# Performance work log

Hardware: AMD Instinct MI355X
Metric: run time of the kernel (lower is better)

## Reference

```python
"""Hybrid decoder layer: parallel sliding-window GQA (with attention sinks, QK-norm, NoPE) and an S5-style diagonal complex SSM branch, merged by per-channel sigmoid gates, followed by a dense SwiGLU FFN.

Inputs:  x (BATCH, SEQ, D_MODEL) float32 plus learned parameters (leading DEPTH axis on per-layer ones).
Output:  (BATCH, SEQ, D_MODEL); the 16 prepended meta tokens are dropped.
"""
import math
import jax, jax.numpy as jnp
from jax import lax
import numpy as np

D_MODEL = 1024
BATCH = 4
SEQ = 8192
DEPTH = 1

N_META = 16
HEAD_DIM = 64
N_Q_HEADS = 16
N_KV_HEADS = 4
GQA_GROUP = N_Q_HEADS // N_KV_HEADS
WINDOW = 128
SSM_WIDTH = D_MODEL
SSM_GROUP_CH = 16
SSM_GROUPS = SSM_WIDTH // SSM_GROUP_CH
SSM_STATE = 64
D_FF = -(-8 * D_MODEL // (3 * 256)) * 256
Q_W = N_Q_HEADS * HEAD_DIM
KV_W = N_KV_HEADS * HEAD_DIM
IN_COLS = Q_W + 2 * KV_W + SSM_WIDTH + 2 * D_MODEL
EPS = 1e-6
DT_MIN = 1e-3
DT_MAX = 1e-1


def rmsnorm(x, g):
    xf = x.astype(jnp.float32)
    xf = xf * lax.rsqrt(jnp.mean(xf * xf, axis=-1, keepdims=True) + EPS)
    return (xf * g.astype(jnp.float32)).astype(x.dtype)


def softmax_with_sink(s, sink):
    sink = sink.astype(jnp.float32)[:, :, None, None]
    m = jnp.maximum(jnp.max(s, axis=-1, keepdims=True), sink)
    e = jnp.exp(s - m)
    return e / (jnp.sum(e, axis=-1, keepdims=True) + jnp.exp(sink - m))


def sliding_window_attention(q, k, v, sinks):
    b, L = q.shape[0], q.shape[1]
    n_blk = (L - N_META) // WINDOW
    scale = HEAD_DIM ** -0.5
    sink = sinks.reshape(N_KV_HEADS, GQA_GROUP)
    qm = q[:, :N_META].reshape(b, N_META, N_KV_HEADS, GQA_GROUP, HEAD_DIM)
    km, vm = k[:, :N_META], v[:, :N_META]
    s_m = jnp.einsum('bqkrd,bskd->bkrqs', qm, km, preferred_element_type=jnp.float32) * scale
    causal = jnp.tril(jnp.ones((N_META, N_META), dtype=bool))
    s_m = jnp.where(causal, s_m, -jnp.inf)
    p_m = softmax_with_sink(s_m, sink).astype(v.dtype)
    o_m = jnp.einsum('bkrqs,bskd->bqkrd', p_m, vm).reshape(b, N_META, Q_W)
    qb = q[:, N_META:].reshape(b, n_blk, WINDOW, N_KV_HEADS, GQA_GROUP, HEAD_DIM)
    kb = k[:, N_META:].reshape(b, n_blk, WINDOW, N_KV_HEADS, HEAD_DIM)
    vb = v[:, N_META:].reshape(b, n_blk, WINDOW, N_KV_HEADS, HEAD_DIM)
    pad = ((0, 0), (1, 0), (0, 0), (0, 0), (0, 0))
    k_prev = jnp.pad(kb[:, :-1], pad)
    v_prev = jnp.pad(vb[:, :-1], pad)
    meta_shape = (b, n_blk, N_META, N_KV_HEADS, HEAD_DIM)
    k_win = jnp.concatenate([jnp.broadcast_to(km[:, None], meta_shape), k_prev, kb], axis=2)
    v_win = jnp.concatenate([jnp.broadcast_to(vm[:, None], meta_shape), v_prev, vb], axis=2)
    s = jnp.einsum('bnqkrd,bnskd->bnkrqs', qb, k_win, preferred_element_type=jnp.float32) * scale
    qi = jnp.arange(WINDOW)[:, None]
    kj = jnp.arange(WINDOW)[None, :]
    blk = jnp.arange(n_blk)[:, None, None]
    meta_vis = jnp.ones((n_blk, WINDOW, N_META), dtype=bool)
    prev_vis = (kj > qi)[None] & (blk > 0)
    cur_vis = jnp.broadcast_to((kj <= qi)[None], (n_blk, WINDOW, WINDOW))
    mask = jnp.concatenate([meta_vis, prev_vis, cur_vis], axis=-1)
    s = jnp.where(mask[None, :, None, None], s, -jnp.inf)
    p = softmax_with_sink(s, sink).astype(v.dtype)
    o_r = jnp.einsum('bnkrqs,bnskd->bnqkrd', p, v_win).reshape(b, n_blk * WINDOW, Q_W)
    return jnp.concatenate([o_m, o_r], axis=1)


def s5_ssm(u, lam_re, lam_im, log_dt, b_re, b_im, c_re, c_im, d_skip):
    bsz, L = u.shape[0], u.shape[1]
    uf = u.astype(jnp.float32)
    ug = uf.reshape(bsz, L, SSM_GROUPS, SSM_GROUP_CH)
    dt = jnp.exp(log_dt.astype(jnp.float32))[:, None]
    lr, li = lam_re.astype(jnp.float32), lam_im.astype(jnp.float32)
    mag = jnp.exp(lr * dt)
    ar, ai = mag * jnp.cos(li * dt), mag * jnp.sin(li * dt)
    den = lr * lr + li * li
    nr, ni = ar - 1.0, ai
    fr, fi = (nr * lr + ni * li) / den, (ni * lr - nr * li) / den
    br, bi = b_re.astype(jnp.float32), b_im.astype(jnp.float32)
    bbar_re = fr[..., None] * br - fi[..., None] * bi
    bbar_im = fr[..., None] * bi + fi[..., None] * br
    xr = jnp.einsum('gpc,blgc->blgp', bbar_re, ug)
    xi = jnp.einsum('gpc,blgc->blgp', bbar_im, ug)
    a_re = jnp.broadcast_to(ar[None, None], (1, L, SSM_GROUPS, SSM_STATE))
    a_im = jnp.broadcast_to(ai[None, None], (1, L, SSM_GROUPS, SSM_STATE))

    def combine(e1, e2):
        a1r, a1i, b1r, b1i = e1
        a2r, a2i, b2r, b2i = e2
        return (a1r * a2r - a1i * a2i,
                a1r * a2i + a1i * a2r,
                a2r * b1r - a2i * b1i + b2r,
                a2r * b1i + a2i * b1r + b2i)

    _, _, sr, si = lax.associative_scan(combine, (a_re, a_im, xr, xi), axis=1)
    y = (jnp.einsum('gcp,blgp->blgc', c_re.astype(jnp.float32), sr)
         - jnp.einsum('gcp,blgp->blgc', c_im.astype(jnp.float32), si))
    y = y.reshape(bsz, L, SSM_WIDTH) + d_skip.astype(jnp.float32) * uf
    return y


def setup_inputs(seed: int = 0) -> dict:
    key = jax.random.key(seed)
    ks = jax.random.split(key, 24)
    f32 = jnp.float32
    nrm = lambda k, shape, s: jax.random.normal(k, shape, f32) * s
    gain = lambda k, shape: 1.0 + 0.02 * jax.random.normal(k, shape, f32)
    n_idx = jnp.arange(SSM_STATE, dtype=f32)
    return {
        "x": nrm(ks[0], (BATCH, SEQ, D_MODEL), 1.0),
        "meta_tokens": nrm(ks[1], (N_META, D_MODEL), 1.0),
        "norm_mix": gain(ks[2], (DEPTH, D_MODEL)),
        "w_in": nrm(ks[3], (DEPTH, D_MODEL, IN_COLS), D_MODEL ** -0.5),
        "q_norm": gain(ks[4], (DEPTH, HEAD_DIM)),
        "k_norm": gain(ks[5], (DEPTH, HEAD_DIM)),
        "attn_sinks": nrm(ks[6], (DEPTH, N_Q_HEADS), 0.5),
        "lam_re": -0.5 + nrm(ks[7], (DEPTH, SSM_GROUPS, SSM_STATE), 0.01),
        "lam_im": math.pi * n_idx + nrm(ks[8], (DEPTH, SSM_GROUPS, SSM_STATE), 0.01),
        "log_dt": jax.random.uniform(ks[9], (DEPTH, SSM_GROUPS), f32, math.log(DT_MIN), math.log(DT_MAX)),
        "ssm_b_re": nrm(ks[10], (DEPTH, SSM_GROUPS, SSM_STATE, SSM_GROUP_CH), (2 * SSM_GROUP_CH) ** -0.5),
        "ssm_b_im": nrm(ks[11], (DEPTH, SSM_GROUPS, SSM_STATE, SSM_GROUP_CH), (2 * SSM_GROUP_CH) ** -0.5),
        "ssm_c_re": nrm(ks[12], (DEPTH, SSM_GROUPS, SSM_GROUP_CH, SSM_STATE), (2 * SSM_STATE) ** -0.5),
        "ssm_c_im": nrm(ks[13], (DEPTH, SSM_GROUPS, SSM_GROUP_CH, SSM_STATE), (2 * SSM_STATE) ** -0.5),
        "ssm_d": nrm(ks[14], (DEPTH, SSM_WIDTH), 1.0),
        "w_glu": nrm(ks[15], (DEPTH, SSM_WIDTH, 2 * D_MODEL), SSM_WIDTH ** -0.5),
        "attn_branch_norm": gain(ks[16], (DEPTH, D_MODEL)),
        "ssm_branch_norm": gain(ks[17], (DEPTH, D_MODEL)),
        "w_out": nrm(ks[18], (DEPTH, D_MODEL, D_MODEL), D_MODEL ** -0.5),
        "norm_ffn": gain(ks[19], (DEPTH, D_MODEL)),
        "w_ffn_in": nrm(ks[20], (DEPTH, D_MODEL, 2 * D_FF), D_MODEL ** -0.5),
        "w_ffn_out": nrm(ks[21], (DEPTH, D_FF, D_MODEL), D_FF ** -0.5),
    }


def reference(x, meta_tokens, norm_mix, w_in, q_norm, k_norm, attn_sinks, lam_re, lam_im, log_dt,
              ssm_b_re, ssm_b_im, ssm_c_re, ssm_c_im, ssm_d, w_glu, attn_branch_norm, ssm_branch_norm,
              w_out, norm_ffn, w_ffn_in, w_ffn_out):
    b = x.shape[0]
    meta = jnp.broadcast_to(meta_tokens.astype(x.dtype)[None], (b, N_META, D_MODEL))
    h = jnp.concatenate([meta, x], axis=1)
    L = h.shape[1]
    offs = np.cumsum([Q_W, KV_W, KV_W, SSM_WIDTH, D_MODEL]).tolist()
    for i in range(DEPTH):
        xn = rmsnorm(h, norm_mix[i])
        proj = xn @ w_in[i]
        q, k, v, u, g_att, g_ssm = jnp.split(proj, offs, axis=-1)
        q = rmsnorm(q.reshape(b, L, N_Q_HEADS, HEAD_DIM), q_norm[i])
        k = rmsnorm(k.reshape(b, L, N_KV_HEADS, HEAD_DIM), k_norm[i])
        v = v.reshape(b, L, N_KV_HEADS, HEAD_DIM)
        attn = sliding_window_attention(q, k, v, attn_sinks[i])
        y = s5_ssm(u, lam_re[i], lam_im[i], log_dt[i], ssm_b_re[i], ssm_b_im[i],
                   ssm_c_re[i], ssm_c_im[i], ssm_d[i])
        z = jax.nn.gelu(y).astype(h.dtype)
        za, zb = jnp.split(z @ w_glu[i], 2, axis=-1)
        ssm = za * jax.nn.sigmoid(zb)
        merged = (jax.nn.sigmoid(g_att) * rmsnorm(attn, attn_branch_norm[i])
                  + jax.nn.sigmoid(g_ssm) * rmsnorm(ssm, ssm_branch_norm[i]))
        h = h + merged @ w_out[i]
        hn = rmsnorm(h, norm_ffn[i])
        gate, up = jnp.split(hn @ w_ffn_in[i], 2, axis=-1)
        h = h + (jax.nn.silu(gate) * up) @ w_ffn_out[i]
    return h[:, N_META:]
```

## Files before the change

### kernel.hip

```cpp
#include <hip/hip_runtime.h>
#include <hip/hip_cooperative_groups.h>
#include <cstdio>
#include <cstdint>
namespace cg = cooperative_groups;
namespace pg8 {
#define PG8_LAS __attribute__((address_space(3)))
typedef unsigned short bf16_t;
typedef short bf16x8 __attribute__((ext_vector_type(8)));
typedef float f32x4 __attribute__((ext_vector_type(4)));
typedef unsigned u32x4 __attribute__((ext_vector_type(4)));
constexpr int BM = 256, BK = 64, HALF = 128, HTB = HALF * BK * 2  , STAGE_BYTES = 8 * HTB, NXCD = 8, WGM = 8;

__host__ __device__ __forceinline__ int lds_byte(int r, int c) { const int st = (r >> 4) * 2 + (c >> 5), rr = r & 15, cc = c & 31, ob = rr * 64 + cc * 2; return st * 1024 + (ob ^ (((ob >> 9) & 1) << 5)); }
__host__ __device__ __forceinline__ void stage_rc(int b, int& R, int& C) { const int st = b / 1024, sb = b % 1024, swz = sb ^ (((sb >> 9) & 1) << 5); R = (st >> 1) * 16 + swz / 64; C = (st & 1) * 32 + (swz % 64) / 2; }
__host__ __device__ __forceinline__ int perm32(int rho) { const int n = rho >> 4, i = rho & 15; return 8 * (i >> 2) + 4 * n + (i & 3); }

struct Unit { int pm, pn; };
struct Gemm { const bf16_t* A; const bf16_t* Bt; int M, N, K; };

struct StaticOrder {
    int nM, nN, nwg, G, c;
    __host__ __device__ void init(int M, int N, int G_, int c_) { nM = M / BM; nN = N / BM; nwg = nM * nN; G = G_; c = c_; }
    __host__ __device__ bool next(int i, Unit& u) const {
        const long L = (long)i * G + c; if (L >= nwg) return false;
// ... 178 lines not shown
constexpr int NTHREADS = 512, NWAVES = 8;
constexpr int LDS_BYTES = 147456;

constexpr size_t MiB = 1u << 20;
constexpr size_t WS_RSTDX = 0;
constexpr size_t WS_ROWSS = 256 * 1024;
constexpr size_t WS_ROWSA = 384 * 1024;
constexpr size_t WS_ROWSB = 800 * 1024;
constexpr size_t WS_ATAB = 512 * 1024;
constexpr size_t WS_ATAB2 = 512 * 1024 + 32768;
constexpr size_t WS_SMETA = 512 * 1024 + 65536;
constexpr size_t WS_BB = 1 * MiB;
constexpr size_t WS_CM = 1 * MiB + 262144;
constexpr size_t WS_WG = 7 * MiB;
constexpr int NQKVU = 2560;
constexpr size_t WS_W1 = 2 * MiB, WS_W2 = 11 * MiB, WS_W3 = 15 * MiB, WS_W4 = 17 * MiB, WS_W5 = 28 * MiB;
constexpr size_t WS_E = 34 * MiB;
constexpr size_t ROWBUF = (size_t)MROWS * DM * 2;
constexpr size_t WS_XB = 44 * MiB;
constexpr size_t WS_Q = 110 * MiB;
constexpr size_t WS_K = 175 * MiB, WS_V = 192 * MiB;
constexpr size_t WS_U = 209 * MiB;
constexpr size_t WS_GA = 274 * MiB, WS_GS = 339 * MiB;
constexpr size_t WS_ATT = 404 * MiB;
constexpr size_t WS_ACT = 110 * MiB;
constexpr size_t WS_END = 470 * MiB;
static_assert(WS_XB + ROWBUF <= WS_Q && WS_Q + ROWBUF <= WS_K && WS_U + ROWBUF <= WS_GA && WS_GA + ROWBUF <= WS_GS && WS_GS + ROWBUF <= WS_ATT && WS_ATT + ROWBUF <= WS_END, "ws map");
static_assert(WS_K + (size_t)MROWS * KVW * 2 <= WS_V && WS_V + (size_t)MROWS * KVW * 2 <= WS_U, "ws map kv");
static_assert(WS_ACT + (size_t)NTOK * DFF * 2 <= WS_GS, "act overlay");

__device__ __forceinline__ unsigned cvt_pk(float lo, float hi) { unsigned r; asm volatile("v_cvt_pk_bf16_f32 %0, %1, %2" : "=v"(r) : "v"(lo), "v"(hi)); return r; }
__device__ __forceinline__ float bf_lo(unsigned w) { return __uint_as_float(w << 16); }
__device__ __forceinline__ float bf_hi(unsigned w) { return __uint_as_float(w & 0xffff0000u); }
__device__ __forceinline__ float fast_sigmoid(float v) { return __builtin_amdgcn_rcpf(1.0f + __builtin_amdgcn_exp2f(-1.4426950408889634f * v)); }
__device__ __forceinline__ float wave_sum(float v) {
#pragma unroll
    for (int o = 1; o < 64; o <<= 1) v += __shfl_xor(v, o);
    return v;
}
#define LDS_WAIT() asm volatile("s_waitcnt lgkmcnt(0)" ::: "memory")

struct EpiProj {
    static constexpr bool PERM = true, AFTER_DRAIN = false;
    bf16 *Q, *K, *V, *U; const float* rstd;
    __device__ __forceinline__ void operator()(const pg8::f32x4 (&acc)[2][2][4][2], const pg8::Unit& u, int wr, int wc, int fr, int fq) const {
        const int pn = u.pn; bf16* base; int ld, ct;
        if (pn < 4) { base = Q; ld = DM; ct = pn; } else if (pn == 4) { base = K; ld = KVW; ct = 0; } else if (pn == 5) { base = V; ld = KVW; ct = 0; } else { base = U; ld = DM; ct = pn - 6; }
        const int row0 = u.pm * 256 + wr * 64 + fr, col0 = ct * 256 + wc * 32 + 8 * fq;
        float rsv[8];
#pragma unroll
        for (int q = 0; q < 8; ++q) rsv[q] = rstd[row0 + (q >> 2) * 128 + (q & 3) * 16];
        asm volatile("" : "+v"(rsv[0]), "+v"(rsv[1]), "+v"(rsv[2]), "+v"(rsv[3]), "+v"(rsv[4]), "+v"(rsv[5]), "+v"(rsv[6]), "+v"(rsv[7]));
#pragma unroll
        for (int ai = 0; ai < 2; ++ai)
#pragma unroll
            for (int m = 0; m < 4; ++m) { const int row = row0 + ai * 128 + m * 16; const float rs = rsv[ai * 4 + m]; bf16* rowp = base + (size_t)row * ld + col0;
#pragma unroll
                for (int bj = 0; bj < 2; ++bj) { pg8::f32x4 v0 = acc[ai][bj][m][0] * rs, v1 = acc[ai][bj][m][1] * rs;
                    u32x4 w; w.x = cvt_pk(v0[0], v0[1]); w.y = cvt_pk(v0[2], v0[3]); w.z = cvt_pk(v1[0], v1[1]); w.w = cvt_pk(v1[2], v1[3]);
                    *(u32x4*)(rowp + bj * 128) = w; } }
    }
};
struct EpiMerge {
    static constexpr bool PERM = true, AFTER_DRAIN = false;
    const bf16* ATT; const bf16* SSM; bf16* MG; const float* rstd; const float* rowsa; const float* rowsb; const float* wa; const float* wsn;
    __device__ __forceinline__ void operator()(const pg8::f32x4 (&acc)[2][2][4][2], const pg8::Unit& u, int wr, int wc, int fr, int fq) const {
// ... 57 lines not shown
        for (int ai = 0; ai < 2; ++ai)
#pragma unroll
            for (int m = 0; m < 4; ++m) { const int row = row0 + ai * 128 + m * 16; const float rs = __builtin_amdgcn_rsqf(rsv[ai * 4 + m] * (1.0f / DM) + EPS); float o[8];
#pragma unroll
                for (int n = 0; n < 2; ++n)
#pragma unroll
                    for (int e = 0; e < 4; ++e) { const float g = acc[ai][0][m][n][e] * rs, up = acc[ai][1][m][n][e] * rs; o[n * 4 + e] = g * fast_sigmoid(g) * up; }
                u32x4 w; w.x = cvt_pk(o[0], o[1]); w.y = cvt_pk(o[2], o[3]); w.z = cvt_pk(o[4], o[5]); w.w = cvt_pk(o[6], o[7]);
                *(u32x4*)(O + (size_t)row * ldc + col0) = w; }
    }
};
struct EpiResid1 {
    static constexpr bool PERM = true, AFTER_DRAIN = false;
    const bf16* XBp; bf16* HB; bf16* HL; float* rowss;
    __device__ __forceinline__ void operator()(const pg8::f32x4 (&acc)[2][2][4][2], const pg8::Unit& u, int wr, int wc, int fr, int fq) const {
        const int row0 = u.pm * 256 + wr * 64 + fr, col0 = u.pn * 256 + wc * 32 + 8 * fq;
#pragma unroll
        for (int ai = 0; ai < 2; ++ai) {
            u32x4 xwv[4][2];
#pragma unroll
            for (int m = 0; m < 4; ++m)
#pragma unroll
                for (int bj = 0; bj < 2; ++bj) xwv[m][bj] = *(const u32x4*)(XBp + (size_t)(row0 + ai * 128 + m * 16) * DM + col0 + bj * 128);
            asm volatile("" : "+v"(xwv[0][0]), "+v"(xwv[0][1]), "+v"(xwv[1][0]), "+v"(xwv[1][1]), "+v"(xwv[2][0]), "+v"(xwv[2][1]), "+v"(xwv[3][0]), "+v"(xwv[3][1]));
#pragma unroll
            for (int m = 0; m < 4; ++m) { const int row = row0 + ai * 128 + m * 16; float ss = 0.f;
#pragma unroll
                for (int bj = 0; bj < 2; ++bj) { const size_t off = (size_t)row * DM + col0 + bj * 128;
                    const u32x4 xw = xwv[m][bj];
                    const pg8::f32x4 h0 = (pg8::f32x4){bf_lo(xw.x), bf_hi(xw.x), bf_lo(xw.y), bf_hi(xw.y)} + acc[ai][bj][m][0], h1 = (pg8::f32x4){bf_lo(xw.z), bf_hi(xw.z), bf_lo(xw.w), bf_hi(xw.w)} + acc[ai][bj][m][1];
                    ss += (h0[0] * h0[0] + h0[1] * h0[1]) + (h0[2] * h0[2] + h0[3] * h0[3]) + (h1[0] * h1[0] + h1[1] * h1[1]) + (h1[2] * h1[2] + h1[3] * h1[3]);
                    u32x4 w; w.x = cvt_pk(h0[0], h0[1]); w.y = cvt_pk(h0[2], h0[3]); w.z = cvt_pk(h1[0], h1[1]); w.w = cvt_pk(h1[2], h1[3]);
                    *(u32x4*)(HB + off) = w;
                    u32x4 l; l.x = cvt_pk(h0[0] - bf_lo(w.x), h0[1] - bf_hi(w.x)); l.y = cvt_pk(h0[2] - bf_lo(w.y), h0[3] - bf_hi(w.y)); l.z = cvt_pk(h1[0] - bf_lo(w.z), h1[1] - bf_hi(w.z)); l.w = cvt_pk(h1[2] - bf_lo(w.w), h1[3] - bf_hi(w.w));
                    *(u32x4*)(HL + off) = l; }
                ss += __shfl_xor(ss, 16); ss += __shfl_xor(ss, 32);
                if (fq == 0) atomicAdd(rowss + row, ss); }
        }
    }
};
struct EpiResid2 {
    static constexpr bool PERM = true, AFTER_DRAIN = false;
    const bf16* HB; const bf16* HL; float* out;
    __device__ __forceinline__ void operator()(const pg8::f32x4 (&acc)[2][2][4][2], const pg8::Unit& u, int wr, int wc, int fr, int fq) const {
        const int row0 = u.pm * 256 + wr * 64 + fr, col0 = u.pn * 256 + wc * 32 + 8 * fq;
#pragma unroll
        for (int p = 0; p < 4; ++p) {
            u32x4 hv[2][2], lv[2][2];
#pragma unroll
            for (int m2 = 0; m2 < 2; ++m2)
#pragma unroll
                for (int bj = 0; bj < 2; ++bj) { const int q = p * 2 + m2; const size_t off = (size_t)(row0 + (q >> 2) * 128 + (q & 3) * 16) * DM + col0 + bj * 128; hv[m2][bj] = *(const u32x4*)(HB + off); lv[m2][bj] = *(const u32x4*)(HL + off); }
            asm volatile("" : "+v"(hv[0][0]), "+v"(hv[0][1]), "+v"(hv[1][0]), "+v"(hv[1][1]), "+v"(lv[0][0]), "+v"(lv[0][1]), "+v"(lv[1][0]), "+v"(lv[1][1]));
#pragma unroll
            for (int m2 = 0; m2 < 2; ++m2) { const int q = p * 2 + m2, ai = q >> 2, m = q & 3; const int row = row0 + ai * 128 + m * 16;
#pragma unroll
                for (int bj = 0; bj < 2; ++bj) { const size_t off = (size_t)row * DM + col0 + bj * 128;
                    const u32x4 h = hv[m2][bj], l = lv[m2][bj];
                    *(pg8::f32x4*)(out + off) = ((pg8::f32x4){bf_lo(h.x), bf_hi(h.x), bf_lo(h.y), bf_hi(h.y)} + (pg8::f32x4){bf_lo(l.x), bf_hi(l.x), bf_lo(l.y), bf_hi(l.y)}) + acc[ai][bj][m][0];
                    *(pg8::f32x4*)(out + off + 4) = ((pg8::f32x4){bf_lo(h.z), bf_hi(h.z), bf_lo(h.w), bf_hi(h.w)} + (pg8::f32x4){bf_lo(l.z), bf_hi(l.z), bf_lo(l.w), bf_hi(l.w)}) + acc[ai][bj][m][1]; } }
        }
    }
};

constexpr int TP = 65, T_SCR_BYTES = 64 * TP * 4;
__device__ __forceinline__ void transpose_item(const float* W, int ldw, const float* gk, int K, int N, bf16* WT, bool glu, LAS float* scr, int item, int lane) {
    const int nblk = N / 64, kb = item / nblk, nb = item % nblk, k0 = 64 * kb, n0 = 64 * nb;
    const int kq = lane >> 4, n4 = (lane & 15) * 4;
    f32x4 v[16];
#pragma unroll
    for (int i = 0; i < 16; ++i) v[i] = *(const f32x4*)(W + (size_t)(k0 + 4 * i + kq) * ldw + n0 + n4);
#pragma unroll
    for (int i = 0; i < 16; ++i) { LAS float* d = scr + (4 * i + kq) * TP + n4; d[0] = v[i].x; d[1] = v[i].y; d[2] = v[i].z; d[3] = v[i].w; }
    LDS_WAIT(); asm volatile("" ::: "memory");
    int d0 = n0; if (glu) { const int half = N / 2, bj = n0 / half, j = n0 % half; d0 = 256 * (j / 128) + 128 * bj + (j % 128); }
    const int c = lane & 7;
    float g[8];
#pragma unroll
    for (int e2 = 0; e2 < 8; ++e2) g[e2] = gk ? gk[k0 + 8 * c + e2] : 1.0f;
#pragma unroll
    for (int j = 0; j < 8; ++j) { const int n = (lane >> 3) + 8 * j; const LAS float* s = scr + (8 * c) * TP + n;
        u32x4 o; o.x = cvt_pk(s[0 * TP] * g[0], s[1 * TP] * g[1]); o.y = cvt_pk(s[2 * TP] * g[2], s[3 * TP] * g[3]); o.z = cvt_pk(s[4 * TP] * g[4], s[5 * TP] * g[5]); o.w = cvt_pk(s[6 * TP] * g[6], s[7 * TP] * g[7]);
        *(u32x4*)(WT + (size_t)(d0 + n) * K + k0 + 8 * c) = o; }
    LDS_WAIT(); asm volatile("" ::: "memory");
}

__device__ __forceinline__ void sincos_small(float x, float& s, float& c) {
    const float n = rintf(x * 0.6366197723675814f);
    float r = fmaf(-n, 1.5703125f, x); r = fmaf(-n, 4.837512969970703125e-4f, r); r = fmaf(-n, 7.54978995489188216e-8f, r);
    const float z = r * r;
    const float sp = r + r * z * (-1.6666654611e-1f + z * (8.3321608736e-3f + z * -1.9515295891e-4f));
    const float cp = 1.0f - 0.5f * z + z * z * (4.166664568298827e-2f + z * (-1.388731625493765e-3f + z * 2.443315711809948e-5f));
    const int q = ((int)n) & 3;
// ... 40 lines not shown
    }
    const int gt = blockIdx.x * NTHREADS + threadIdx.x, NGT = gridDim.x * NTHREADS;
    float* rowss = (float*)(ws + WS_ROWSS);
    float* rowsa = (float*)(ws + WS_ROWSA); float* rowsb = (float*)(ws + WS_ROWSB);
    for (int i = gt; i < NTOK; i += NGT) { rowss[i] = 0.f; rowsa[i] = 0.f; rowsb[i] = 0.f; }
    if (gt < NGRP * NST) {
        const int g = gt >> 6, p = gt & 63;
        const float dt = expf(a.in[9][g]), lr = a.in[7][gt], li = a.in[8][gt];
        const float mag = expf(lr * dt); float sn, cs; sincos_small(li * dt, sn, cs);
        const float ar = mag * cs, ai = mag * sn, den = lr * lr + li * li, nr = ar - 1.0f, ni = ai;
        const float fr = (nr * lr + ni * li) / den, fi = (ni * lr - nr * li) / den;
        ((f32x2*)(ws + WS_ATAB))[gt] = (f32x2){ar, ai};
        float pr = ar, pi = ai;
#pragma unroll
        for (int i = 0; i < 8; ++i) { const float tr = pr * pr - pi * pi, ti = 2.0f * pr * pi; pr = tr; pi = ti; }
        ((f32x2*)(ws + WS_ATAB2))[gt] = (f32x2){pr, pi};
        bf16* BB = (bf16*)(ws + WS_BB); bf16* CM = (bf16*)(ws + WS_CM);
        const int rre = g * 128 + (p >> 5) * 64 + (p & 31), rim = rre + 32;
        const float* bre = a.in[10] + (size_t)gt * 16; const float* bim = a.in[11] + (size_t)gt * 16;
#pragma unroll
        for (int c = 0; c < 16; c += 2) {
            const float br0 = bre[c], bi0 = bim[c], br1 = bre[c + 1], bi1 = bim[c + 1];
            *(unsigned*)(BB + (size_t)rre * 16 + c) = cvt_pk(fr * br0 - fi * bi0, fr * br1 - fi * bi1);
            *(unsigned*)(BB + (size_t)rim * 16 + c) = cvt_pk(fr * bi0 + fi * br0, fr * bi1 + fi * br1);
        }
#pragma unroll
        for (int c = 0; c < 16; ++c) {
            const float cr = a.in[12][((size_t)g * 16 + c) * 64 + p], ci = a.in[13][((size_t)g * 16 + c) * 64 + p];
            *(unsigned*)(CM + ((size_t)g * 16 + c) * 128 + 2 * p) = cvt_pk(cr, -ci);
        }
    }
}

constexpr int KP = 144, VP = 144, NKEY = 416;
constexpr int ATT_K_OFF = 0, ATT_V_OFF = NKEY * KP;
static_assert(ATT_V_OFF + NKEY * VP <= 131072, "attention LDS");
__device__ __forceinline__ int crow(int r, int hi) { return (r & 3) + 8 * (r >> 2) + 4 * hi; }

__device__ __forceinline__ void attn_item(const Args& a, LAS unsigned char* lds, int item, int wave, int lane) {
    unsigned char* ws = a.ws;
    const bf16* QB = (const bf16*)(ws + WS_Q); const bf16* KB = (const bf16*)(ws + WS_K); const bf16* VB = (const bf16*)(ws + WS_V); bf16* ATT = (bf16*)(ws + WS_ATT);
    const int blk0 = (item & 31) * 2, kvh = (item >> 5) & 3, b = item >> 7;
    const int tid = threadIdx.x;
    const float* knw = a.in[5];
    for (int idx = tid; idx < NKEY * 8; idx += NTHREADS) {
        const int key = idx >> 3, ck = idx & 7; int row = -1;
        if (key < 16) row = META_ROW + key;
        else if (key < 32) row = -1;
        else if (key < 160) row = blk0 > 0 ? b * SEQ + (blk0 - 1) * 128 + (key - 32) : -1;
        else row = b * SEQ + blk0 * 128 + (key - 160);
        u32x4 kw = (u32x4){0u, 0u, 0u, 0u}, vw = (u32x4){0u, 0u, 0u, 0u};
        if (row >= 0) { kw = *(const u32x4*)(KB + (size_t)row * KVW + kvh * 64 + ck * 8); vw = *(const u32x4*)(VB + (size_t)row * KVW + kvh * 64 + ck * 8); }
        float kf[8] = {bf_lo(kw.x), bf_hi(kw.x), bf_lo(kw.y), bf_hi(kw.y), bf_lo(kw.z), bf_hi(kw.z), bf_lo(kw.w), bf_hi(kw.w)};
        float ss = 0.f;
#pragma unroll
        for (int e = 0; e < 8; ++e) ss += kf[e] * kf[e];
        ss += __shfl_xor(ss, 1); ss += __shfl_xor(ss, 2); ss += __shfl_xor(ss, 4);
        const float rs = __builtin_amdgcn_rsqf(ss * (1.0f / 64.0f) + EPS);
        const f32x4 g0 = *(const f32x4*)(knw + ck * 8), g1 = *(const f32x4*)(knw + ck * 8 + 4);
        u32x4 o; o.x = cvt_pk(kf[0] * rs * g0.x, kf[1] * rs * g0.y); o.y = cvt_pk(kf[2] * rs * g0.z, kf[3] * rs * g0.w);
        o.z = cvt_pk(kf[4] * rs * g1.x, kf[5] * rs * g1.y); o.w = cvt_pk(kf[6] * rs * g1.z, kf[7] * rs * g1.w);
        *(LAS u32x4*)(lds + ATT_K_OFF + key * KP + ck * 16) = o;
        *(LAS u32x4*)(lds + ATT_V_OFF + key * VP + ck * 16) = vw;
    }
    __syncthreads();
    const int r = wave >> 1, qh = wave & 1, hq = kvh * 4 + r, ql = lane & 31, hi = lane >> 5;
    const float sink = a.in[6][hq];
    const float* qnw = a.in[4];
    const float L2E = 1.4426950408889634f;
    for (int q4 = 0; q4 < 4; ++q4) {
        const int bl = q4 >> 1, qb = q4 & 1, blk = blk0 + bl;
        const int qblk = 2 * qh + qb;
        const size_t qrow = (size_t)b * SEQ + blk * 128 + qblk * 32 + ql;
        bf16x8 qf[4];
        {
            u32x4 qw[4]; float ss = 0.f;
#pragma unroll
            for (int ks = 0; ks < 4; ++ks) { qw[ks] = *(const u32x4*)(QB + qrow * DM + hq * 64 + 16 * ks + 8 * hi);
                const unsigned ww[4] = {qw[ks].x, qw[ks].y, qw[ks].z, qw[ks].w};
#pragma unroll
                for (int e = 0; e < 4; ++e) { const float lo = bf_lo(ww[e]), h2 = bf_hi(ww[e]); ss += lo * lo + h2 * h2; } }
            ss += __shfl_xor(ss, 32);
            const float rs = __builtin_amdgcn_rsqf(ss * (1.0f / 64.0f) + EPS) * 0.125f;
#pragma unroll
            for (int ks = 0; ks < 4; ++ks) { const f32x4 g0 = *(const f32x4*)(qnw + 16 * ks + 8 * hi), g1 = *(const f32x4*)(qnw + 16 * ks + 8 * hi + 4);
                u32x4 o; o.x = cvt_pk(bf_lo(qw[ks].x) * rs * g0.x, bf_hi(qw[ks].x) * rs * g0.y); o.y = cvt_pk(bf_lo(qw[ks].y) * rs * g0.z, bf_hi(qw[ks].y) * rs * g0.w);
                o.z = cvt_pk(bf_lo(qw[ks].z) * rs * g1.x, bf_hi(qw[ks].z) * rs * g1.y); o.w = cvt_pk(bf_lo(qw[ks].w) * rs * g1.z, bf_hi(qw[ks].w) * rs * g1.w);
                qf[ks] = __builtin_bit_cast(bf16x8, o); }
        }
        f32x16 S[6];
#pragma unroll
        for (int i = 0; i < 6; ++i) {
            const int kb = (i == 0) ? 0 : 4 * bl + qblk + i;
            f32x16 acc;
#pragma unroll
            for (int e = 0; e < 16; ++e) acc[e] = 0.f;
// ... 4 lines not shown
        }
        const float NEG = -INFINITY;
#pragma unroll
        for (int e = 0; e < 16; ++e) { const int kr = crow(e, hi);
            if (kr >= 16) S[0][e] = NEG;
            if (!(kr > ql)) S[1][e] = NEG;
            if (!(kr <= ql)) S[5][e] = NEG; }
        if (blk == 0) {
#pragma unroll
            for (int i = 1; i < 6; ++i) if (qblk + i <= 4) {
#pragma unroll
                for (int e = 0; e < 16; ++e) S[i][e] = NEG; }
        }
        float mx = sink;
#pragma unroll
        for (int i = 0; i < 6; ++i)
#pragma unroll
            for (int e = 0; e < 16; ++e) mx = fmaxf(mx, S[i][e]);
        mx = fmaxf(mx, __shfl_xor(mx, 32));
        float den = 0.f; const float mb = mx * L2E;
        bf16x8 pf[6][2];
#pragma unroll
        for (int i = 0; i < 6; ++i) {
            float ev[16];
#pragma unroll
            for (int e = 0; e < 16; ++e) { ev[e] = __builtin_amdgcn_exp2f(S[i][e] * L2E - mb); den += ev[e]; }
#pragma unroll
            for (int h = 0; h < 2; ++h) { u32x4 o; o.x = cvt_pk(ev[8 * h + 0], ev[8 * h + 1]); o.y = cvt_pk(ev[8 * h + 2], ev[8 * h + 3]); o.z = cvt_pk(ev[8 * h + 4], ev[8 * h + 5]); o.w = cvt_pk(ev[8 * h + 6], ev[8 * h + 7]);
                pf[i][h] = __builtin_bit_cast(bf16x8, o); }
        }
        den += __shfl_xor(den, 32);
        den += __builtin_amdgcn_exp2f(sink * L2E - mb);
        const float inv = 1.0f / den; float ssq = 0.f;
        const unsigned vlane = (unsigned)(size_t)lds + (unsigned)ATT_V_OFF + (unsigned)((4 * hi + ((lane & 15) >> 2)) * VP + (16 * ((lane >> 4) & 1) + 4 * (lane & 3)) * 2);
#pragma unroll
        for (int db = 0; db < 2; ++db) {
            f32x16 O;
#pragma unroll
            for (int e = 0; e < 16; ++e) O[e] = 0.f;
            const unsigned baseM = vlane + (unsigned)(db * 64), baseW = baseM + (unsigned)((4 * bl + qblk) * 32 * VP);
            u32x2 tv[24];
            asm volatile("ds_read_b64_tr_b16 %0, %24 offset:0\n\tds_read_b64_tr_b16 %1, %24 offset:1152\n\tds_read_b64_tr_b16 %2, %24 offset:2304\n\tds_read_b64_tr_b16 %3, %24 offset:3456\n\tds_read_b64_tr_b16 %4, %25 offset:4608\n\tds_read_b64_tr_b16 %5, %25 offset:5760\n\tds_read_b64_tr_b16 %6, %25 offset:6912\n\tds_read_b64_tr_b16 %7, %25 offset:8064\n\tds_read_b64_tr_b16 %8, %25 offset:9216\n\tds_read_b64_tr_b16 %9, %25 offset:10368\n\tds_read_b64_tr_b16 %10, %25 offset:11520\n\tds_read_b64_tr_b16 %11, %25 offset:12672\n\tds_read_b64_tr_b16 %12, %25 offset:13824\n\tds_read_b64_tr_b16 %13, %25 offset:14976\n\tds_read_b64_tr_b16 %14, %25 offset:16128\n\tds_read_b64_tr_b16 %15, %25 offset:17280\n\tds_read_b64_tr_b16 %16, %25 offset:18432\n\tds_read_b64_tr_b16 %17, %25 offset:19584\n\tds_read_b64_tr_b16 %18, %25 offset:20736\n\tds_read_b64_tr_b16 %19, %25 offset:21888\n\tds_read_b64_tr_b16 %20, %25 offset:23040\n\tds_read_b64_tr_b16 %21, %25 offset:24192\n\tds_read_b64_tr_b16 %22, %25 offset:25344\n\tds_read_b64_tr_b16 %23, %25 offset:26496\n\ts_waitcnt lgkmcnt(0)"
                         : "=&v"(tv[0]), "=&v"(tv[1]), "=&v"(tv[2]), "=&v"(tv[3]), "=&v"(tv[4]), "=&v"(tv[5]), "=&v"(tv[6]), "=&v"(tv[7]), "=&v"(tv[8]), "=&v"(tv[9]), "=&v"(tv[10]), "=&v"(tv[11]), "=&v"(tv[12]), "=&v"(tv[13]), "=&v"(tv[14]), "=&v"(tv[15]), "=&v"(tv[16]), "=&v"(tv[17]), "=&v"(tv[18]), "=&v"(tv[19]), "=&v"(tv[20]), "=&v"(tv[21]), "=&v"(tv[22]), "=&v"(tv[23])
                         : "v"(baseM), "v"(baseW) : "memory");
#pragma unroll
            for (int i = 0; i < 6; ++i) {
#pragma unroll
                for (int h = 0; h < 2; ++h) { const int k = (i * 2 + h) * 2;
                    const u32x4 vv = (u32x4){tv[k].x, tv[k].y, tv[k + 1].x, tv[k + 1].y};
                    O = __builtin_amdgcn_mfma_f32_32x32x16_bf16(__builtin_bit_cast(bf16x8, vv), pf[i][h], O, 0, 0, 0); } }
#pragma unroll
            for (int g = 0; g < 4; ++g) { const float o0 = O[4 * g] * inv, o1 = O[4 * g + 1] * inv, o2 = O[4 * g + 2] * inv, o3 = O[4 * g + 3] * inv; ssq += (o0 * o0 + o1 * o1) + (o2 * o2 + o3 * o3);
                u32x2 w; w.x = cvt_pk(o0, o1); w.y = cvt_pk(o2, o3);
                *(u32x2*)(ATT + qrow * DM + hq * 64 + db * 32 + 8 * g + 4 * hi) = w; }
        }
        ssq += __shfl_xor(ssq, 32);
        if (hi == 0) atomicAdd((float*)(ws + WS_ROWSA) + qrow, ssq);
    }
    __syncthreads();
}

constexpr int SP = 272;
__device__ __forceinline__ float gelu_tanh(float y) { const float t = y + 0.044715f * y * y * y; return y * __builtin_amdgcn_rcpf(1.0f + __builtin_amdgcn_exp2f(-2.302208198f * t)); }
__device__ __forceinline__ f32x2 pk_fma(f32x2 a, f32x2 b, f32x2 c) { return __builtin_elementwise_fma(a, b, c); }

template <bool FINAL>
__device__ __forceinline__ void ssm_item(const Args& a, LAS unsigned char* lds, int item, int wave, int lane) {
    static_assert(NCHUNK == 32 && CHUNK == 256, "item decode");
    unsigned char* ws = a.ws;
    const bf16* U = (const bf16*)(ws + WS_U); bf16* Z = (bf16*)(ws + WS_Q);
    float* E = (float*)(ws + WS_E);
    const bool meta = (!FINAL) && item >= 256;
    const int oct = item & 7, cp = (item >> 3) & 15, bp = (item >> 7) & 1;
    const int g = oct * 8 + wave, j = lane & 31, hi = lane >> 5;
    const int b0 = bp * 2, c0 = 2 * cp;
    bf16x8 bbf[4];
#pragma unroll
    for (int k = 0; k < 4; ++k) bbf[k] = *(const bf16x8*)((const bf16*)(ws + WS_BB) + ((size_t)g * 128 + k * 32 + j) * 16 + 8 * hi);
    const f32x2 a0 = ((const f32x2*)(ws + WS_ATAB))[g * 64 + j], a1 = ((const f32x2*)(ws + WS_ATAB))[g * 64 + 32 + j];
    const f32x2 a0x = (f32x2){a0.x, a0.x}, a0y = (f32x2){a0.y, a0.y}, na0y = (f32x2){-a0.y, -a0.y}, a1x = (f32x2){a1.x, a1.x}, a1y = (f32x2){a1.y, a1.y}, na1y = (f32x2){-a1.y, -a1.y};
    f32x2 s0r = (f32x2){0.f, 0.f}, s0i = s0r, s1r = s0r, s1i = s0r;
    bf16x8 cmf[4]; f32x4 dsk;
// ... 192 lines not shown
    unsigned* barw = (unsigned*)(ws + WS_BAR);
    XcdBarrier bar = xcd_barrier_post(barw, MISC + 8);
    if (a.never) grid.sync();

    p0_prologue(a, lds, wave, lane);
    xcd_barrier(bar);
    meta_proj(a, wave, lane);
    { pg8::Gemm g{(const pg8::bf16_t*)(ws + WS_XB), (const pg8::bf16_t*)(ws + WS_W1), NTOK, NQKVU, DM}; pg8::StaticOrder S; S.init(NTOK, NQKVU, G, c);
      EpiProj E{(bf16*)(ws + WS_Q), (bf16*)(ws + WS_K), (bf16*)(ws + WS_V), (bf16*)(ws + WS_U), (const float*)(ws + WS_RSTDX)};
      pg8::gemm_phase<EpiProj, pg8::StaticOrder, true, true>(lds, g, S, E); }
    xcd_barrier(bar);
    for (int it = c; it < 512; it += G) attn_item(a, lds, it, wave, lane);
    for (int it = c; it < 256 + 8; it += G) ssm_item<false>(a, lds, it, wave, lane);
    xcd_barrier(bar);
    for (int it = c; it < 256; it += G) ssm_item<true>(a, lds, it, wave, lane);
    xcd_barrier(bar);
    { pg8::Gemm g{(const pg8::bf16_t*)(ws + WS_Q), (const pg8::bf16_t*)(ws + WS_W2), NTOK, 2048, DM}; pg8::StaticOrder S; S.init(NTOK, 2048, G, c);
      EpiGlu E{(bf16*)(ws + WS_U), DM, (float*)(ws + WS_ROWSB)};
      pg8::gemm_phase<EpiGlu, pg8::StaticOrder, true, true>(lds, g, S, E); }
    xcd_barrier(bar);
    { pg8::Gemm g{(const pg8::bf16_t*)(ws + WS_XB), (const pg8::bf16_t*)(ws + WS_WG), NTOK, 2048, DM}; pg8::StaticOrder S; S.init(NTOK, 2048, G, c);
      EpiMerge E{(const bf16*)(ws + WS_ATT), (const bf16*)(ws + WS_U), (bf16*)(ws + WS_Q), (const float*)(ws + WS_RSTDX), (const float*)(ws + WS_ROWSA), (const float*)(ws + WS_ROWSB), a.in[16], a.in[17]};
      pg8::gemm_phase<EpiMerge, pg8::StaticOrder, true, true>(lds, g, S, E); }
    xcd_barrier(bar);
    { pg8::Gemm g{(const pg8::bf16_t*)(ws + WS_Q), (const pg8::bf16_t*)(ws + WS_W3), NTOK, DM, DM}; pg8::StaticOrder S; S.init(NTOK, DM, G, c);
      EpiResid1 E{(const bf16*)(ws + WS_XB), (bf16*)(ws + WS_ATT), (bf16*)(ws + WS_GS), (float*)(ws + WS_ROWSS)};
      pg8::gemm_phase<EpiResid1, pg8::StaticOrder, true, true>(lds, g, S, E); }
    xcd_barrier(bar);
    { pg8::Gemm g{(const pg8::bf16_t*)(ws + WS_ATT), (const pg8::bf16_t*)(ws + WS_W4), NTOK, 2 * DFF, DM}; pg8::StaticOrder S; S.init(NTOK, 2 * DFF, G, c);
      EpiSwiglu E{(bf16*)(ws + WS_ACT), DFF, (const float*)(ws + WS_ROWSS)};
      pg8::gemm_phase<EpiSwiglu, pg8::StaticOrder, true, true>(lds, g, S, E); }
    xcd_barrier(bar);
    { pg8::Gemm g{(const pg8::bf16_t*)(ws + WS_ACT), (const pg8::bf16_t*)(ws + WS_W5), NTOK, DM, DFF}; pg8::StaticOrder S; S.init(NTOK, DM, G, c);
      EpiResid2 E{(const bf16*)(ws + WS_ATT), (const bf16*)(ws + WS_GS), a.out};
      pg8::gemm_phase<EpiResid2, pg8::StaticOrder, true, true>(lds, g, S, E); }
}

extern "C" void kernel_launch(void* const* d_in, const int* in_sizes, int n_in, void* d_out, int out_size, void* d_ws, size_t ws_size, hipStream_t stream) {
    static int grid = 0;
    if (grid == 0) {
        if (n_in != 22 || in_sizes[0] != NTOK * DM || out_size != NTOK * DM || ws_size < WS_END) { fprintf(stderr, "kernel_launch: unexpected shapes (n_in %d, in0 %d, out %d, ws %zu)\n", n_in, n_in > 0 ? in_sizes[0] : -1, out_size, ws_size); grid = -1; return; }
        int dev = 0, cus = 0, per_cu = 0;
        (void)hipGetDevice(&dev); (void)hipDeviceGetAttribute(&cus, hipDeviceAttributeMultiprocessorCount, dev);
        if (hipFuncSetAttribute((const void*)mk_fwd, hipFuncAttributeMaxDynamicSharedMemorySize, LDS_BYTES) != hipSuccess) { fprintf(stderr, "kernel_launch: hipFuncSetAttribute failed\n"); grid = -1; return; }
        if (hipOccupancyMaxActiveBlocksPerMultiprocessor(&per_cu, (const void*)mk_fwd, NTHREADS, LDS_BYTES) != hipSuccess || per_cu < 1) { fprintf(stderr, "kernel_launch: occupancy query says %d; nothing launched\n", per_cu); grid = -1; return; }
        (void)hipGetLastError();
        grid = cus;
    }
    if (grid < 0) return;
    Args a{};
    for (int i = 0; i < 22; ++i) a.in[i] = (const float*)d_in[i];
    a.out = (float*)d_out; a.ws = (unsigned char*)d_ws;
    if (hipMemsetAsync((unsigned char*)d_ws + WS_BAR, 0, XCD_BAR_WORDS * 4, stream) != hipSuccess) { fprintf(stderr, "kernel_launch: memset of the barrier words failed\n"); return; }
    void* args[] = {&a};
    hipError_t e = hipLaunchCooperativeKernel((const void*)mk_fwd, dim3(grid), dim3(NTHREADS), args, LDS_BYTES, stream);
    if (e != hipSuccess) fprintf(stderr, "cooperative launch failed: %s (grid %d)\n", hipGetErrorString(e), grid);
}
```

Measured before the change: 1.228 ms.

## Store residual as fp16 copy and transpose V in LDS for attention

The residual epilogue now writes a full fp16 copy of the hidden state instead of a bf16 hi/lo residual pair. The final residual epilogue then reads one fp16 buffer instead of two bf16 buffers, which halves that read traffic but lowers the precision of the residual path (fp16 range and mantissa). Separately, attention V is stored transposed in LDS with scalar 16-bit writes, so the PV MFMA operands can be read with plain 64-bit LDS loads instead of ds_read_b64_tr_b16. The transposed layout adds many small LDS stores and may cause bank conflicts.

```diff
diff --git a/kernel.hip b/kernel.hip
--- a/kernel.hip
+++ b/kernel.hip
@@ -234,6 +234,9 @@
 __device__ __forceinline__ unsigned cvt_pk(float lo, float hi) { unsigned r; asm volatile("v_cvt_pk_bf16_f32 %0, %1, %2" : "=v"(r) : "v"(lo), "v"(hi)); return r; }
 __device__ __forceinline__ float bf_lo(unsigned w) { return __uint_as_float(w << 16); }
 __device__ __forceinline__ float bf_hi(unsigned w) { return __uint_as_float(w & 0xffff0000u); }
+__device__ __forceinline__ unsigned pk_f16(float lo, float hi) { const _Float16 a = (_Float16)lo, b = (_Float16)hi; return (unsigned)__builtin_bit_cast(unsigned short, a) | ((unsigned)__builtin_bit_cast(unsigned short, b) << 16); }
+__device__ __forceinline__ float f16_lo(unsigned w) { return (float)__builtin_bit_cast(_Float16, (unsigned short)(w & 0xffffu)); }
+__device__ __forceinline__ float f16_hi(unsigned w) { return (float)__builtin_bit_cast(_Float16, (unsigned short)(w >> 16)); }
 __device__ __forceinline__ float fast_sigmoid(float v) { return __builtin_amdgcn_rcpf(1.0f + __builtin_amdgcn_exp2f(-1.4426950408889634f * v)); }
 __device__ __forceinline__ float wave_sum(float v) {
 #pragma unroll
@@ -357,7 +360,7 @@
                     ss += (h0[0] * h0[0] + h0[1] * h0[1]) + (h0[2] * h0[2] + h0[3] * h0[3]) + (h1[0] * h1[0] + h1[1] * h1[1]) + (h1[2] * h1[2] + h1[3] * h1[3]);
                     u32x4 w; w.x = cvt_pk(h0[0], h0[1]); w.y = cvt_pk(h0[2], h0[3]); w.z = cvt_pk(h1[0], h1[1]); w.w = cvt_pk(h1[2], h1[3]);
                     *(u32x4*)(HB + off) = w;
-                    u32x4 l; l.x = cvt_pk(h0[0] - bf_lo(w.x), h0[1] - bf_hi(w.x)); l.y = cvt_pk(h0[2] - bf_lo(w.y), h0[3] - bf_hi(w.y)); l.z = cvt_pk(h1[0] - bf_lo(w.z), h1[1] - bf_hi(w.z)); l.w = cvt_pk(h1[2] - bf_lo(w.w), h1[3] - bf_hi(w.w));
+                    u32x4 l; l.x = pk_f16(h0[0], h0[1]); l.y = pk_f16(h0[2], h0[3]); l.z = pk_f16(h1[0], h1[1]); l.w = pk_f16(h1[2], h1[3]);
                     *(u32x4*)(HL + off) = l; }
                 ss += __shfl_xor(ss, 16); ss += __shfl_xor(ss, 32);
                 if (fq == 0) atomicAdd(rowss + row, ss); }
@@ -366,24 +369,23 @@
 };
 struct EpiResid2 {
     static constexpr bool PERM = true, AFTER_DRAIN = false;
-    const bf16* HB; const bf16* HL; float* out;
+    const bf16* HF; float* out;
     __device__ __forceinline__ void operator()(const pg8::f32x4 (&acc)[2][2][4][2], const pg8::Unit& u, int wr, int wc, int fr, int fq) const {
         const int row0 = u.pm * 256 + wr * 64 + fr, col0 = u.pn * 256 + wc * 32 + 8 * fq;
 #pragma unroll
-        for (int p = 0; p < 4; ++p) {
-            u32x4 hv[2][2], lv[2][2];
-#pragma unroll
-            for (int m2 = 0; m2 < 2; ++m2)
-#pragma unroll
-                for (int bj = 0; bj < 2; ++bj) { const int q = p * 2 + m2; const size_t off = (size_t)(row0 + (q >> 2) * 128 + (q & 3) * 16) * DM + col0 + bj * 128; hv[m2][bj] = *(const u32x4*)(HB + off); lv[m2][bj] = *(const u32x4*)(HL + off); }
-            asm volatile("" : "+v"(hv[0][0]), "+v"(hv[0][1]), "+v"(hv[1][0]), "+v"(hv[1][1]), "+v"(lv[0][0]), "+v"(lv[0][1]), "+v"(lv[1][0]), "+v"(lv[1][1]));
-#pragma unroll
-            for (int m2 = 0; m2 < 2; ++m2) { const int q = p * 2 + m2, ai = q >> 2, m = q & 3; const int row = row0 + ai * 128 + m * 16;
-#pragma unroll
-                for (int bj = 0; bj < 2; ++bj) { const size_t off = (size_t)row * DM + col0 + bj * 128;
-                    const u32x4 h = hv[m2][bj], l = lv[m2][bj];
-                    *(pg8::f32x4*)(out + off) = ((pg8::f32x4){bf_lo(h.x), bf_hi(h.x), bf_lo(h.y), bf_hi(h.y)} + (pg8::f32x4){bf_lo(l.x), bf_hi(l.x), bf_lo(l.y), bf_hi(l.y)}) + acc[ai][bj][m][0];
-                    *(pg8::f32x4*)(out + off + 4) = ((pg8::f32x4){bf_lo(h.z), bf_hi(h.z), bf_lo(h.w), bf_hi(h.w)} + (pg8::f32x4){bf_lo(l.z), bf_hi(l.z), bf_lo(l.w), bf_hi(l.w)}) + acc[ai][bj][m][1]; } }
+        for (int ai = 0; ai < 2; ++ai) {
+            u32x4 hv[4][2];
+#pragma unroll
+            for (int m = 0; m < 4; ++m)
+#pragma unroll
+                for (int bj = 0; bj < 2; ++bj) hv[m][bj] = *(const u32x4*)(HF + (size_t)(row0 + ai * 128 + m * 16) * DM + col0 + bj * 128);
+            asm volatile("" : "+v"(hv[0][0]), "+v"(hv[0][1]), "+v"(hv[1][0]), "+v"(hv[1][1]), "+v"(hv[2][0]), "+v"(hv[2][1]), "+v"(hv[3][0]), "+v"(hv[3][1]));
+#pragma unroll
+            for (int m = 0; m < 4; ++m) { const int row = row0 + ai * 128 + m * 16;
+#pragma unroll
+                for (int bj = 0; bj < 2; ++bj) { const size_t off = (size_t)row * DM + col0 + bj * 128; const u32x4 h = hv[m][bj];
+                    *(pg8::f32x4*)(out + off) = (pg8::f32x4){f16_lo(h.x), f16_hi(h.x), f16_lo(h.y), f16_hi(h.y)} + acc[ai][bj][m][0];
+                    *(pg8::f32x4*)(out + off + 4) = (pg8::f32x4){f16_lo(h.z), f16_hi(h.z), f16_lo(h.w), f16_hi(h.w)} + acc[ai][bj][m][1]; } }
         }
     }
 };
@@ -490,9 +492,9 @@
     }
 }
 
-constexpr int KP = 144, VP = 144, NKEY = 416;
+constexpr int KP = 144, VP = 840, NKEY = 416;
 constexpr int ATT_K_OFF = 0, ATT_V_OFF = NKEY * KP;
-static_assert(ATT_V_OFF + NKEY * VP <= 131072, "attention LDS");
+static_assert(ATT_V_OFF + 64 * VP <= 131072, "attention LDS");
 __device__ __forceinline__ int crow(int r, int hi) { return (r & 3) + 8 * (r >> 2) + 4 * hi; }
 
 __device__ __forceinline__ void attn_item(const Args& a, LAS unsigned char* lds, int item, int wave, int lane) {
@@ -519,7 +521,10 @@
         u32x4 o; o.x = cvt_pk(kf[0] * rs * g0.x, kf[1] * rs * g0.y); o.y = cvt_pk(kf[2] * rs * g0.z, kf[3] * rs * g0.w);
         o.z = cvt_pk(kf[4] * rs * g1.x, kf[5] * rs * g1.y); o.w = cvt_pk(kf[6] * rs * g1.z, kf[7] * rs * g1.w);
         *(LAS u32x4*)(lds + ATT_K_OFF + key * KP + ck * 16) = o;
-        *(LAS u32x4*)(lds + ATT_V_OFF + key * VP + ck * 16) = vw;
+        LAS unsigned short* vt = (LAS unsigned short*)(lds + ATT_V_OFF + (ck * 8) * VP + key * 2);
+        const unsigned vv[4] = {vw.x, vw.y, vw.z, vw.w};
+#pragma unroll
+        for (int e = 0; e < 4; ++e) { vt[(2 * e) * (VP / 2)] = (unsigned short)(vv[e] & 0xffffu); vt[(2 * e + 1) * (VP / 2)] = (unsigned short)(vv[e] >> 16); }
     }
     __syncthreads();
     const int r = wave >> 1, qh = wave & 1, hq = kvh * 4 + r, ql = lane & 31, hi = lane >> 5;
@@ -590,22 +595,18 @@
         den += __shfl_xor(den, 32);
         den += __builtin_amdgcn_exp2f(sink * L2E - mb);
         const float inv = 1.0f / den; float ssq = 0.f;
-        const unsigned vlane = (unsigned)(size_t)lds + (unsigned)ATT_V_OFF + (unsigned)((4 * hi + ((lane & 15) >> 2)) * VP + (16 * ((lane >> 4) & 1) + 4 * (lane & 3)) * 2);
 #pragma unroll
         for (int db = 0; db < 2; ++db) {
             f32x16 O;
 #pragma unroll
             for (int e = 0; e < 16; ++e) O[e] = 0.f;
-            const unsigned baseM = vlane + (unsigned)(db * 64), baseW = baseM + (unsigned)((4 * bl + qblk) * 32 * VP);
-            u32x2 tv[24];
-            asm volatile("ds_read_b64_tr_b16 %0, %24 offset:0\n\tds_read_b64_tr_b16 %1, %24 offset:1152\n\tds_read_b64_tr_b16 %2, %24 offset:2304\n\tds_read_b64_tr_b16 %3, %24 offset:3456\n\tds_read_b64_tr_b16 %4, %25 offset:4608\n\tds_read_b64_tr_b16 %5, %25 offset:5760\n\tds_read_b64_tr_b16 %6, %25 offset:6912\n\tds_read_b64_tr_b16 %7, %25 offset:8064\n\tds_read_b64_tr_b16 %8, %25 offset:9216\n\tds_read_b64_tr_b16 %9, %25 offset:10368\n\tds_read_b64_tr_b16 %10, %25 offset:11520\n\tds_read_b64_tr_b16 %11, %25 offset:12672\n\tds_read_b64_tr_b16 %12, %25 offset:13824\n\tds_read_b64_tr_b16 %13, %25 offset:14976\n\tds_read_b64_tr_b16 %14, %25 offset:16128\n\tds_read_b64_tr_b16 %15, %25 offset:17280\n\tds_read_b64_tr_b16 %16, %25 offset:18432\n\tds_read_b64_tr_b16 %17, %25 offset:19584\n\tds_read_b64_tr_b16 %18, %25 offset:20736\n\tds_read_b64_tr_b16 %19, %25 offset:21888\n\tds_read_b64_tr_b16 %20, %25 offset:23040\n\tds_read_b64_tr_b16 %21, %25 offset:24192\n\tds_read_b64_tr_b16 %22, %25 offset:25344\n\tds_read_b64_tr_b16 %23, %25 offset:26496\n\ts_waitcnt lgkmcnt(0)"
-                         : "=&v"(tv[0]), "=&v"(tv[1]), "=&v"(tv[2]), "=&v"(tv[3]), "=&v"(tv[4]), "=&v"(tv[5]), "=&v"(tv[6]), "=&v"(tv[7]), "=&v"(tv[8]), "=&v"(tv[9]), "=&v"(tv[10]), "=&v"(tv[11]), "=&v"(tv[12]), "=&v"(tv[13]), "=&v"(tv[14]), "=&v"(tv[15]), "=&v"(tv[16]), "=&v"(tv[17]), "=&v"(tv[18]), "=&v"(tv[19]), "=&v"(tv[20]), "=&v"(tv[21]), "=&v"(tv[22]), "=&v"(tv[23])
-                         : "v"(baseM), "v"(baseW) : "memory");
-#pragma unroll
-            for (int i = 0; i < 6; ++i) {
-#pragma unroll
-                for (int h = 0; h < 2; ++h) { const int k = (i * 2 + h) * 2;
-                    const u32x4 vv = (u32x4){tv[k].x, tv[k].y, tv[k + 1].x, tv[k + 1].y};
+#pragma unroll
+            for (int i = 0; i < 6; ++i) { const int kb = (i == 0) ? 0 : 4 * bl + qblk + i;
+#pragma unroll
+                for (int h = 0; h < 2; ++h) {
+                    const LAS unsigned char* vp = lds + ATT_V_OFF + (db * 32 + ql) * VP + (kb * 32 + 16 * h + 4 * hi) * 2;
+                    const u32x2 v0 = *(const LAS u32x2*)vp, v1 = *(const LAS u32x2*)(vp + 16);
+                    const u32x4 vv = (u32x4){v0.x, v0.y, v1.x, v1.y};
                     O = __builtin_amdgcn_mfma_f32_32x32x16_bf16(__builtin_bit_cast(bf16x8, vv), pf[i][h], O, 0, 0, 0); } }
 #pragma unroll
             for (int g = 0; g < 4; ++g) { const float o0 = O[4 * g] * inv, o1 = O[4 * g + 1] * inv, o2 = O[4 * g + 2] * inv, o3 = O[4 * g + 3] * inv; ssq += (o0 * o0 + o1 * o1) + (o2 * o2 + o3 * o3);
@@ -864,7 +865,7 @@
       pg8::gemm_phase<EpiSwiglu, pg8::StaticOrder, true, true>(lds, g, S, E); }
     xcd_barrier(bar);
     { pg8::Gemm g{(const pg8::bf16_t*)(ws + WS_ACT), (const pg8::bf16_t*)(ws + WS_W5), NTOK, DM, DFF}; pg8::StaticOrder S; S.init(NTOK, DM, G, c);
-      EpiResid2 E{(const bf16*)(ws + WS_ATT), (const bf16*)(ws + WS_GS), a.out};
+      EpiResid2 E{(const bf16*)(ws + WS_GS), a.out};
       pg8::gemm_phase<EpiResid2, pg8::StaticOrder, true, true>(lds, g, S, E); }
 }
 
```

Result: no change. 1.211 ms (-1.3%).
